# Kernel tuning notes

Measured on AMD Instinct MI355X. Metric: run time of the kernel, lower is better.

## Reference

```python
import math
import jax
import jax.numpy as jnp
from jax import lax
import numpy as np

D_MODEL = 1024
BATCH = 8
SEQ = 4096
DEPTH = 2

HEAD_DIM = 64
D_FF = 2816
ROPE_THETA = 10000.0
NORM_EPS = 1e-6
NEG_INF = -1e30

A_HEADS = 4
A_VDIM = 2 * HEAD_DIM
A_OUT = A_HEADS * A_VDIM
A_QBLOCK = 128
A_SIZES = (2 * A_HEADS * HEAD_DIM, 2 * A_HEADS * HEAD_DIM, A_OUT)
A_COLS = sum(A_SIZES)

B_HEADS = 8
B_DIM = B_HEADS * HEAD_DIM
B_W_RANK = 64
B_A_RANK = 64
B_G_RANK = 128
B_GN_EPS = 64e-5
B_SIZES = (B_DIM, B_DIM, B_DIM, B_W_RANK, B_A_RANK, B_G_RANK)
B_COLS = sum(B_SIZES)
AB_COLS = A_COLS + B_COLS

C_HEADS = 8
C_KV_GROUPS = 2
C_HPG = C_HEADS // C_KV_GROUPS
C_OUT = C_HEADS * HEAD_DIM
C_KVW = C_KV_GROUPS * HEAD_DIM
CMP_BLOCK = 32
CMP_STRIDE = 16
CMP_HIDDEN = 256
SLC_BLOCK = 64
N_SELECT = 16
WINDOW = 512
C_QBLOCK = 64
FORCE_BONUS = 1e4
C_SIZES = (C_OUT, C_KVW, C_KVW, C_KVW, C_KVW, C_KVW, C_KVW, 3 * C_HEADS)
C_COLS = sum(C_SIZES)

D_HEADS = 4
D_QK = 64
D_V = 128
D_OUT = D_HEADS * D_V
D_CHUNK = 64
D_CONV = 4
D_SIZES = (D_HEADS * D_QK, D_HEADS * D_QK, D_OUT, D_HEADS, D_HEADS, D_OUT)
D_COLS = sum(D_SIZES)
CD_COLS = C_COLS + D_COLS


def rmsnorm(x, w, eps=NORM_EPS):
    xf = x.astype(jnp.float32)
    y = xf * lax.rsqrt(jnp.mean(xf * xf, axis=-1, keepdims=True) + eps)
    return (y * w.astype(jnp.float32)).astype(x.dtype)


def split_cols(p, sizes):
    return jnp.split(p, [int(c) for c in np.cumsum(sizes)[:-1]], axis=-1)


def rope_tables(pos):
    inv = jnp.asarray(ROPE_THETA ** (-np.arange(0, HEAD_DIM, 2, dtype=np.float32) / HEAD_DIM), jnp.float32)
    ang = pos[:, None] * inv[None, :]
    ang = jnp.concatenate([ang, ang], axis=-1)
    return jnp.cos(ang), jnp.sin(ang)


def apply_rope(x, cos, sin):
    x1, x2 = jnp.split(x, 2, axis=-1)
    rot = jnp.concatenate([-x2, x1], axis=-1)
    return (x * cos + rot * sin).astype(x.dtype)


def swiglu(x, wg, wu, wd):
    return (jax.nn.silu(x @ wg) * (x @ wu)) @ wd


def lambda_init(layer):
    return 0.8 - 0.6 * math.exp(-0.3 * layer)


def diff_attention(qa, ka, va, lam, subln_w, lam_init, cos, sin):
    B, T, _ = qa.shape
    q = apply_rope(qa.reshape(B, T, A_HEADS, 2, HEAD_DIM).transpose(0, 2, 3, 1, 4), cos, sin) * (HEAD_DIM ** -0.5)
    k = apply_rope(ka.reshape(B, T, A_HEADS, 2, HEAD_DIM).transpose(0, 2, 3, 1, 4), cos, sin)
    v = va.reshape(B, T, A_HEADS, A_VDIM).transpose(0, 2, 1, 3)
    lam32 = lam.astype(jnp.float32)
    lam_full = jnp.exp(jnp.sum(lam32[0] * lam32[1])) - jnp.exp(jnp.sum(lam32[2] * lam32[3])) + lam_init
    nb = T // A_QBLOCK
    qb = q.reshape(B, A_HEADS, 2, nb, A_QBLOCK, HEAD_DIM).transpose(3, 0, 1, 2, 4, 5)
    kpos = jnp.arange(T)

    def block(args):
        qi, i = args
        s = jnp.einsum('bhcqd,bhckd->bhcqk', qi, k).astype(jnp.float32)
        qpos = i * A_QBLOCK + jnp.arange(A_QBLOCK)
        mask = kpos[None, :] <= qpos[:, None]
        p = jax.nn.softmax(jnp.where(mask, s, NEG_INF), axis=-1)
        attn = p[:, :, 0] - lam_full * p[:, :, 1]
        return jnp.einsum('bhqk,bhke->bhqe', attn.astype(v.dtype), v)

    o = lax.map(block, (qb, jnp.arange(nb)))
    o = o.transpose(1, 0, 3, 2, 4).reshape(B, T, A_HEADS, A_VDIM)
    o = rmsnorm(o, subln_w) * (1.0 - lam_init)
    return o.reshape(B, T, A_OUT)


def rwkv7_time_mix(p, mu, w0, w2, a0, a2, g2, k_k, k_a, r_k, ln_w, ln_b):
    B, T, _ = p.shape
    prev = jnp.pad(p[:, :-1], ((0, 0), (1, 0), (0, 0)))
    xm = p + (prev - p) * mu
    r, k, v, wl, al, gl = split_cols(xm, B_SIZES)
    w = -jax.nn.softplus(-(w0 + jnp.tanh(wl) @ w2)) - 0.5
    a = jax.nn.sigmoid(a0 + al @ a2)
    g = jax.nn.sigmoid(gl) @ g2

    def heads(z):
        return z.reshape(B, T, B_HEADS, HEAD_DIM).astype(jnp.float32)

    kk = heads(k * k_k)
    kk = kk * lax.rsqrt(jnp.sum(kk * kk, axis=-1, keepdims=True) + 1e-12)
    k = k * (1.0 + (a - 1.0) * k_a)
    r_h, k_h, v_h, a_h = heads(r), heads(k), heads(v), heads(a)
    decay = jnp.exp(-jnp.exp(heads(w)))

    def step(S, inp):
        r_t, w_t, k_t, v_t, kk_t, a_t = inp
        S = (S * w_t[:, :, None, :]
             - jnp.einsum('bhvk,bhk->bhv', S, kk_t)[..., None] * (kk_t * a_t)[:, :, None, :]
             + v_t[..., None] * k_t[:, :, None, :])
        return S, jnp.einsum('bhvk,bhk->bhv', S, r_t)

    def tm(z):
        return z.transpose(1, 0, 2, 3)

    S0 = jnp.zeros((B, B_HEADS, HEAD_DIM, HEAD_DIM), jnp.float32)
    _, y = lax.scan(step, S0, (tm(r_h), tm(decay), tm(k_h), tm(v_h), tm(kk), tm(a_h)))
    y = y.transpose(1, 0, 2, 3)
    mean = jnp.mean(y, axis=-1, keepdims=True)
    var = jnp.mean(jnp.square(y - mean), axis=-1, keepdims=True)
    y = (y - mean) * lax.rsqrt(var + B_GN_EPS) * ln_w.reshape(B_HEADS, HEAD_DIM) + ln_b.reshape(B_HEADS, HEAD_DIM)
    bonus = jnp.sum(r_h * k_h * r_k, axis=-1, keepdims=True) * v_h
    out = (y + bonus).reshape(B, T, B_DIM).astype(p.dtype)
    return out * g


def compress_blocks(z, pe, w1, w2):
    B, G, T, d = z.shape
    n_cmp = (T - CMP_BLOCK) // CMP_STRIDE + 1
    idx = CMP_STRIDE * np.arange(n_cmp)[:, None] + np.arange(CMP_BLOCK)[None, :]
    blocks = (z[:, :, idx] + pe).reshape(B, G, n_cmp, CMP_BLOCK * d)
    return jax.nn.gelu(blocks @ w1) @ w2


def selection_map(n_cmp, n_slc):
    c0 = CMP_STRIDE * np.arange(n_cmp)[:, None]
    s0 = SLC_BLOCK * np.arange(n_slc)[None, :]
    shared = np.clip(np.minimum(c0 + CMP_BLOCK, s0 + SLC_BLOCK) - np.maximum(c0, s0), 0, None)
    return jnp.asarray(shared / CMP_BLOCK, jnp.float32)


def native_sparse_attention(q, kc, vc, ks, vs, kw, vw, gate_logits,
                            pe_k, w1_k, w2_k, pe_v, w1_v, w2_v, cos, sin):
    B, T, _ = q.shape
    dt = q.dtype
    q = apply_rope(q.reshape(B, T, C_KV_GROUPS, C_HPG, HEAD_DIM).transpose(0, 2, 3, 1, 4), cos, sin) * (HEAD_DIM ** -0.5)

    def groups(z):
        return z.reshape(B, T, C_KV_GROUPS, HEAD_DIM).transpose(0, 2, 1, 3)

    kc, vc, ks, vs, kw, vw = [groups(z) for z in (kc, vc, ks, vs, kw, vw)]
    ks = apply_rope(ks, cos, sin)
    kw = apply_rope(kw, cos, sin)
    n_cmp = (T - CMP_BLOCK) // CMP_STRIDE + 1
    cmp_end = CMP_STRIDE * np.arange(n_cmp) + CMP_BLOCK - 1
    ccos, csin = rope_tables(jnp.asarray(cmp_end, jnp.float32))
    k_cmp = apply_rope(compress_blocks(kc, pe_k, w1_k, w2_k), ccos, csin)
    v_cmp = compress_blocks(vc, pe_v, w1_v, w2_v)
    n_slc = T // SLC_BLOCK
    n_sel = min(N_SELECT, n_slc)
    sel_map = selection_map(n_cmp, n_slc)
    ks_blocks = ks.reshape(B, C_KV_GROUPS, n_slc, SLC_BLOCK, HEAD_DIM)
    vs_blocks = vs.reshape(B, C_KV_GROUPS, n_slc, SLC_BLOCK, HEAD_DIM)
    kw_pad = jnp.pad(kw, ((0, 0), (0, 0), (WINDOW, 0), (0, 0)))
    vw_pad = jnp.pad(vw, ((0, 0), (0, 0), (WINDOW, 0), (0, 0)))
    gates = jax.nn.sigmoid(gate_logits).reshape(B, T, C_KV_GROUPS, C_HPG, 3).transpose(0, 2, 3, 1, 4)
    b_idx = jnp.arange(B)[:, None, None, None]
    g_idx = jnp.arange(C_KV_GROUPS)[None, :, None, None]
    blk = jnp.arange(n_slc)
    cmp_end_j = jnp.asarray(cmp_end)

    def block(i):
        s0 = i * C_QBLOCK
        t = s0 + jnp.arange(C_QBLOCK)
        qi = lax.dynamic_slice_in_dim(q, s0, C_QBLOCK, axis=3)
        mc = cmp_end_j[None, :] <= t[:, None]
        sc = jnp.einsum('bghqd,bgnd->bghqn', qi, k_cmp).astype(jnp.float32)
        pc = jnp.where(mc, jax.nn.softmax(jnp.where(mc, sc, NEG_INF), axis=-1), 0.0)
        o_cmp = jnp.einsum('bghqn,bgne->bghqe', pc.astype(dt), v_cmp)
        imp = jnp.einsum('bghqn,nj->bgqj', pc, sel_map)
        cur = t // SLC_BLOCK
        forced = (blk[None, :] == 0) | (blk[None, :] == cur[:, None]) | (blk[None, :] == cur[:, None] - 1)
        valid = blk[None, :] * SLC_BLOCK <= t[:, None]
        score = jnp.where(valid, imp + jnp.where(forced, FORCE_BONUS, 0.0), NEG_INF)
        _, sel = lax.top_k(score, n_sel)
        kg = ks_blocks[b_idx, g_idx, sel]
        vg = vs_blocks[b_idx, g_idx, sel]
        pos = sel[..., None] * SLC_BLOCK + jnp.arange(SLC_BLOCK)
        ms = (pos <= t[:, None, None])[:, :, None]
        ss = jnp.where(ms, jnp.einsum('bghqd,bgqnkd->bghqnk', qi, kg).astype(jnp.float32), NEG_INF)
        ps = jax.nn.softmax(ss.reshape(B, C_KV_GROUPS, C_HPG, C_QBLOCK, -1), axis=-1).reshape(ss.shape)
        o_slc = jnp.einsum('bghqnk,bgqnke->bghqe', ps.astype(dt), vg)
        kwi = lax.dynamic_slice_in_dim(kw_pad, s0, C_QBLOCK + WINDOW, axis=2)
        vwi = lax.dynamic_slice_in_dim(vw_pad, s0, C_QBLOCK + WINDOW, axis=2)
        wpos = s0 - WINDOW + jnp.arange(C_QBLOCK + WINDOW)
        mw = (wpos[None, :] <= t[:, None]) & (wpos[None, :] > t[:, None] - WINDOW) & (wpos[None, :] >= 0)
        sw = jnp.einsum('bghqd,bgkd->bghqk', qi, kwi).astype(jnp.float32)
        pw = jax.nn.softmax(jnp.where(mw, sw, NEG_INF), axis=-1)
        o_win = jnp.einsum('bghqk,bgke->bghqe', pw.astype(dt), vwi)
        gi = lax.dynamic_slice_in_dim(gates, s0, C_QBLOCK, axis=3)
        return gi[..., 0:1] * o_cmp + gi[..., 1:2] * o_slc + gi[..., 2:3] * o_win

    o = lax.map(block, jnp.arange(T // C_QBLOCK))
    return o.transpose(1, 0, 4, 2, 3, 5).reshape(B, T, C_OUT)


def causal_conv(x, w, b):
    K, T = w.shape[0], x.shape[1]
    xp = jnp.pad(x, ((0, 0), (K - 1, 0), (0, 0)))
    return sum(xp[:, j:j + T] * w[j] for j in range(K)) + b

# ... rest of the reference not shown
```

## Files before the change

kernel.hip:

```cpp
#include <hip/hip_runtime.h>
#include <hip/hip_cooperative_groups.h>
#include <stdint.h>
#include <cstdio>
#include <cstring>
namespace cg = cooperative_groups;

#ifndef MEGA
#define MEGA 1
#endif

typedef unsigned short bf16_t;
using bf16x8 = __attribute__((ext_vector_type(8))) short;
using f32x4 = __attribute__((ext_vector_type(4))) float;
using f32x2 = __attribute__((ext_vector_type(2))) float;

#define NTHR 256
constexpr int T_ = 4096, NB_ = 8, DM = 1024, FF = 2816, MTOK = NB_ * T_;
constexpr int LDAB = 3328, LDCD = 2944;
constexpr size_t MiB = 1048576;
constexpr size_t OFF_WGU = 0;
constexpr size_t SZ_WGU = 11 * MiB;
constexpr size_t OFF_WD = 44 * MiB;
constexpr size_t SZ_WD = 5767168;
constexpr size_t OFF_WINAB = 66 * MiB;
// ... 135 lines not shown
__device__ __forceinline__ void phase_prep(KP P, unsigned char* smraw) {
  const int tid = tidx();
  for (int v = bidx(); v < TR_EARLY; v += gridDim.x) transpose_tile(P, tr_early_tile(v), smraw);
  const int gtid = bidx() * NTHR + tid, gsz = gridDim.x * NTHR;
  float2* rope = reinterpret_cast<float2*>(P->ws + OFF_ROPE);
  for (int i = gtid; i < T_ * 32; i += gsz) {
    int t = i >> 5, d = i & 31;
    float inv = powf(10000.f, -(float)(2 * d) / 64.f);
    float ang = (float)t * inv;
    rope[i] = make_float2(cosf(ang), sinf(ang));
  }
  {
    bf16_t* w = reinterpret_cast<bf16_t*>(P->ws + OFF_WINCD) + (size_t)2848 * 1024;
    for (int i = gtid; i < 96 * 1024; i += gsz) w[i] = 0;
    bf16_t* a = reinterpret_cast<bf16_t*>(P->ws + OFF_W2K) + 64 * 256;
    bf16_t* b = reinterpret_cast<bf16_t*>(P->ws + OFF_W2V) + 64 * 256;
    for (int i = gtid; i < 64 * 256; i += gsz) { a[i] = 0; b[i] = 0; }
  }
  if (bidx() < 2) {
    const float* pe = (bidx() == 0) ? P->in[27] : P->in[30];
    const float* w1 = (bidx() == 0) ? P->in[28] : P->in[31];
    float acc = 0.f;
    for (int k = 0; k < 2048; ++k) acc += pe[k] * w1[(size_t)k * 256 + tid];
    reinterpret_cast<float*>(P->ws + OFF_BIAS1)[bidx() * 256 + tid] = acc;
  }
  if (bidx() == 2 && tid < 64) {
    const float* lam = P->in[12];
    float a = lam[tid] * lam[64 + tid], b = lam[128 + tid] * lam[192 + tid];
    for (int o = 32; o; o >>= 1) { a += __shfl_xor(a, o); b += __shfl_xor(b, o); }
    if (tid == 0) {
      float* misc = reinterpret_cast<float*>(P->ws + OFF_MISC);
      misc[0] = expf(a) - expf(b) + 0.2f;
    }
  }
  if (bidx() == 4) {
    unsigned* xb = reinterpret_cast<unsigned*>(P->ws + OFF_XBAR);
    for (int i = tid; i < 3456; i += NTHR) xb[i] = 0u;
  }
  if (bidx() == 3 && tid == 0) {
    unsigned* cnt = reinterpret_cast<unsigned*>(P->ws + OFF_MISC + 64);
    cnt[0] = 0; cnt[1] = 0; cnt[2] = 0; cnt[3] = 0;
  }
}

__device__ __forceinline__ void phase_rmsnorm(const float* __restrict__ src, const float* __restrict__ w, bf16_t* __restrict__ dst) {
  const int lane = tidx() & 63, wid = tidx() >> 6;
  for (int row = bidx() * 4 + wid; row < MTOK; row += gridDim.x * 4) {
    const float4* s4 = reinterpret_cast<const float4*>(src + (size_t)row * DM);
    float4 v[4]; float ss = 0.f;
#pragma unroll
    for (int i = 0; i < 4; ++i) { v[i] = s4[lane + 64 * i]; ss += v[i].x * v[i].x + v[i].y * v[i].y + v[i].z * v[i].z + v[i].w * v[i].w; }
    for (int o = 32; o; o >>= 1) ss += __shfl_xor(ss, o);
    float r = rsqrtf(ss * (1.f / DM) + 1e-6f);
#pragma unroll
    for (int i = 0; i < 4; ++i) {
      float4 ww = reinterpret_cast<const float4*>(w)[lane + 64 * i];
      uint2 o = pack4(v[i].x * r * ww.x, v[i].y * r * ww.y, v[i].z * r * ww.z, v[i].w * r * ww.w);
      *reinterpret_cast<uint2*>(dst + (size_t)row * DM + (lane + 64 * i) * 4) = o;
    }
  }
}
__device__ __forceinline__ void phase_finalnorm(float* __restrict__ x, const float* __restrict__ w) {
  const int lane = tidx() & 63, wid = tidx() >> 6;
  for (int row = bidx() * 4 + wid; row < MTOK; row += gridDim.x * 4) {
    float4* s4 = reinterpret_cast<float4*>(x + (size_t)row * DM);
    float4 v[4]; float ss = 0.f;
#pragma unroll
    for (int i = 0; i < 4; ++i) { v[i] = s4[lane + 64 * i]; ss += v[i].x * v[i].x + v[i].y * v[i].y + v[i].z * v[i].z + v[i].w * v[i].w; }
    for (int o = 32; o; o >>= 1) ss += __shfl_xor(ss, o);
    float r = rsqrtf(ss * (1.f / DM) + 1e-6f);
#pragma unroll
    for (int i = 0; i < 4; ++i) {
      float4 ww = reinterpret_cast<const float4*>(w)[lane + 64 * i];
      s4[lane + 64 * i] = make_float4(v[i].x * r * ww.x, v[i].y * r * ww.y, v[i].z * r * ww.z, v[i].w * r * ww.w);
    }
  }
}

struct ALoadPlain {
  const bf16_t* A; int lda;
  __device__ __forceinline__ const bf16_t* ptr(int row, int kt) const { return A + (size_t)row * lda + kt * 64; }
};
struct ALoadCmp {
  const bf16_t* p; int colbase;
  __device__ __forceinline__ const bf16_t* ptr(int row, int kt) const {
    int bg = row >> 8, n = row & 255, b = bg >> 1, g = bg & 1;
    int t = min(16 * n + kt, T_ - 1);
    return p + ((size_t)(b * T_ + t)) * LDCD + colbase + g * 64;
  }
};

__device__ __forceinline__ int swz32(int row, int chunk) { return row * 64 + ((chunk ^ ((-(row >> 2)) & 3)) << 4); }
template <class AF, class EPI>
__device__ __forceinline__ void gemm_tile(const AF& af, const bf16_t* __restrict__ Bt, int K, int tm, int tn,
                                          const EPI& epi, unsigned char* sm, bool pre_issued = false, int ntm = -1, int ntn = -1) {
  const int tid = tidx(), lane = tid & 63, wid = tid >> 6;
  const int wm = wid >> 1, wn = wid & 1, c16 = lane & 15, g = lane >> 4;
  const int lr = tid >> 2, lc = tid & 3;
  const int nk = K >> 5;
  f32x4 acc[4][8];
#pragma unroll
  for (int i = 0; i < 4; ++i)
#pragma unroll
    for (int j = 0; j < 8; ++j) acc[i][j] = f32x4{0.f, 0.f, 0.f, 0.f};
  const int gc = (lc ^ ((-(lr >> 2)) & 3)) * 8;
  const bf16_t* bp = Bt + (size_t)(tn * 128 + lr) * K + gc;
  const int row0 = tm * 256 + lr;
  typedef __attribute__((address_space(3))) unsigned* ldsp_t;
#define GLD(KT, BASE) { const int k_ = (KT); const int ko_ = (k_ & 1) * 32 + gc;                                \
    unsigned char* d_ = (BASE) + tid * 16;                                                                      \
    __builtin_amdgcn_global_load_lds((const unsigned*)(af.ptr(row0, k_ >> 1) + ko_), (ldsp_t)(d_), 16, 0, 0);             \
    __builtin_amdgcn_global_load_lds((const unsigned*)(af.ptr(row0 + 64, k_ >> 1) + ko_), (ldsp_t)(d_ + 4096), 16, 0, 0);  \
    __builtin_amdgcn_global_load_lds((const unsigned*)(af.ptr(row0 + 128, k_ >> 1) + ko_), (ldsp_t)(d_ + 8192), 16, 0, 0); \
    __builtin_amdgcn_global_load_lds((const unsigned*)(af.ptr(row0 + 192, k_ >> 1) + ko_), (ldsp_t)(d_ + 12288), 16, 0, 0);\
    __builtin_amdgcn_global_load_lds((const unsigned*)(bp + k_ * 32), (ldsp_t)(d_ + 16384), 16, 0, 0);                    \
    __builtin_amdgcn_global_load_lds((const unsigned*)(bp + (size_t)64 * K + k_ * 32), (ldsp_t)(d_ + 20480), 16, 0, 0); }
#define CMP(BASE) { const unsigned char* sA_ = (BASE); const unsigned char* sB_ = sA_ + 16384;                 \
    bf16x8 wf[4], xf[8];                                                                                        \
    _Pragma("unroll") for (int i = 0; i < 4; ++i) wf[i] = *reinterpret_cast<const bf16x8*>(sB_ + swz32(wn * 64 + i * 16 + c16, g));   \
    _Pragma("unroll") for (int i = 0; i < 8; ++i) xf[i] = *reinterpret_cast<const bf16x8*>(sA_ + swz32(wm * 128 + i * 16 + c16, g));  \
    __builtin_amdgcn_s_setprio(1);                                                                              \
    _Pragma("unroll") for (int mi = 0; mi < 4; ++mi)                                                            \
      _Pragma("unroll") for (int ni = 0; ni < 8; ++ni) acc[mi][ni] = MFMA(wf[mi], xf[ni], acc[mi][ni]);         \
    __builtin_amdgcn_s_setprio(0); }
  if (!pre_issued) { GLD(0, sm) }
  asm volatile("s_waitcnt vmcnt(0)" ::: "memory");
  __syncthreads();
  for (int kt = 0; kt < nk; kt += 2) {
    GLD(kt + 1, sm + 24576)
    CMP(sm)
    asm volatile("s_waitcnt vmcnt(0)" ::: "memory");
    __syncthreads();
    if (kt + 2 < nk) { GLD(kt + 2, sm) }
    CMP(sm + 24576)
    asm volatile("s_waitcnt vmcnt(0)" ::: "memory");
    __syncthreads();
  }
#undef GLD
#undef CMP
  if (ntm >= 0) {
    const bf16_t* nbp = Bt + (size_t)(ntn * 128 + lr) * K + gc;
    const int nrow0 = ntm * 256 + lr;
    unsigned char* d_ = sm + tid * 16;
    __builtin_amdgcn_global_load_lds((const unsigned*)(af.ptr(nrow0, 0) + gc), (ldsp_t)(d_), 16, 0, 0);
    __builtin_amdgcn_global_load_lds((const unsigned*)(af.ptr(nrow0 + 64, 0) + gc), (ldsp_t)(d_ + 4096), 16, 0, 0);
    __builtin_amdgcn_global_load_lds((const unsigned*)(af.ptr(nrow0 + 128, 0) + gc), (ldsp_t)(d_ + 8192), 16, 0, 0);
    __builtin_amdgcn_global_load_lds((const unsigned*)(af.ptr(nrow0 + 192, 0) + gc), (ldsp_t)(d_ + 12288), 16, 0, 0);
    __builtin_amdgcn_global_load_lds((const unsigned*)(nbp), (ldsp_t)(d_ + 16384), 16, 0, 0);
    __builtin_amdgcn_global_load_lds((const unsigned*)(nbp + (size_t)64 * K), (ldsp_t)(d_ + 20480), 16, 0, 0);
  }
#pragma unroll
  for (int hf = 0; hf < 2; ++hf) {
    __builtin_amdgcn_sched_barrier(0);
    f32x4 sub[4][4];
#pragma unroll
    for (int mi = 0; mi < 4; ++mi)
#pragma unroll
      for (int ni = 0; ni < 4; ++ni) sub[mi][ni] = acc[mi][hf * 4 + ni];
    epi(sub, tm * 256 + wm * 128 + hf * 64, tn * 128 + wn * 64, lane);
  }
}

template <class AF, class EPI>
__device__ __forceinline__ void gemm_phase(const AF& af, const bf16_t* Bt, int K, int ntm, int ntn, const EPI& epi, unsigned char* sm) {
  const int total = ntm * ntn;
  bool pre = false;
  for (int i = bidx(); i < total; i += gridDim.x) {
    int x = i & 7, j = i >> 3;
    int grp = j / (8 * ntn), r = j - grp * 8 * ntn;
    int tn = r >> 3, tml = grp * 8 + (r & 7);
    int tm = tml * 8 + x;
    int i2 = i + gridDim.x, ntm2 = -1, ntn2 = -1;
    if (i2 < total) {
      int x2 = i2 & 7, j2 = i2 >> 3;
      int grp2 = j2 / (8 * ntn), r2 = j2 - grp2 * 8 * ntn;
      ntn2 = r2 >> 3; ntm2 = (grp2 * 8 + (r2 & 7)) * 8 + x2;
    }
    gemm_tile(af, Bt, K, tm, tn, epi, sm, pre, ntm2, ntn2);
    pre = (ntm2 >= 0);
  }
}

struct EpiGateUp {
  bf16_t* hid;
  __device__ __forceinline__ void operator()(f32x4 (&acc)[4][4], int tb, int cb, int lane) const {
    const int c16 = lane & 15, g = lane >> 4;
#pragma unroll
    for (int mi = 0; mi < 2; ++mi)
#pragma unroll
      for (int ni = 0; ni < 4; ++ni) {
        float h[4];
#pragma unroll
        for (int j = 0; j < 4; ++j) { float gg = acc[mi][ni][j], uu = acc[mi + 2][ni][j]; h[j] = gg / (1.f + __expf(-gg)) * uu; }
        int f = (cb >> 6) * 32 + mi * 16 + g * 4;
        int tok = tb + ni * 16 + c16;
        *reinterpret_cast<uint2*>(hid + (size_t)tok * FF + f) = pack4(h[0], h[1], h[2], h[3]);
      }
  }
};
struct EpiResid {
  const float* src; float* dst; float alpha;
  __device__ __forceinline__ void operator()(f32x4 (&acc)[4][4], int tb, int cb, int lane) const {
    const int c16 = lane & 15, g = lane >> 4;
#pragma unroll
    for (int mi = 0; mi < 4; ++mi) {
#pragma unroll
      for (int ni = 0; ni < 4; ++ni) {
        size_t o = (size_t)(tb + ni * 16 + c16) * DM + cb + mi * 16 + g * 4;
        float4 s = *reinterpret_cast<const float4*>(src + o);
        *reinterpret_cast<float4*>(dst + o) = make_float4(s.x + alpha * acc[mi][ni][0], s.y + alpha * acc[mi][ni][1],
                                                          s.z + alpha * acc[mi][ni][2], s.w + alpha * acc[mi][ni][3]);
      }
    }
  }
};
__device__ __forceinline__ void rope_wave(f32x4 (&acc)[4][4], int tb, int lane, const float2* rope, float scale) {
  const int c16 = lane & 15, g = lane >> 4;
#pragma unroll
  for (int ni = 0; ni < 4; ++ni) {
    int t = (tb + ni * 16 + c16) & (T_ - 1);
#pragma unroll
    for (int mi = 0; mi < 2; ++mi)
#pragma unroll
      for (int j = 0; j < 4; ++j) {
        float2 cs = rope[t * 32 + mi * 16 + g * 4 + j];
        float x1 = acc[mi][ni][j], x2 = acc[mi + 2][ni][j];
        acc[mi][ni][j] = (x1 * cs.x - x2 * cs.y) * scale;
        acc[mi + 2][ni][j] = (x2 * cs.x + x1 * cs.y) * scale;
      }
  }
}
__device__ __forceinline__ void store_p(f32x4 (&acc)[4][4], int tb, int cb, int lane, bf16_t* p, int ld) {
  const int c16 = lane & 15, g = lane >> 4;
#pragma unroll
  for (int mi = 0; mi < 4; ++mi)
#pragma unroll
    for (int ni = 0; ni < 4; ++ni)
      *reinterpret_cast<uint2*>(p + (size_t)(tb + ni * 16 + c16) * ld + cb + mi * 16 + g * 4) =
          pack4(acc[mi][ni][0], acc[mi][ni][1], acc[mi][ni][2], acc[mi][ni][3]);
}
__device__ __forceinline__ void store_vt(f32x4 (&acc)[4][4], int tb, int lane, bf16_t* vt, int ebase) {
  const int c16 = lane & 15, g = lane >> 4;
#pragma unroll
  for (int ni = 0; ni < 4; ++ni) {
    int t = (tb + ni * 16 + c16) & (T_ - 1);
#pragma unroll
    for (int mi = 0; mi < 4; ++mi)
#pragma unroll
      for (int j = 0; j < 4; ++j) vt[(size_t)(ebase + mi * 16 + g * 4 + j) * T_ + t] = f2bf(acc[mi][ni][j]);
  }
}
struct EpiWinAB {
  bf16_t* p; bf16_t* vta; const float2* rope;
  __device__ __forceinline__ void operator()(f32x4 (&acc)[4][4], int tb, int cb, int lane) const {
    if (cb < 1024) rope_wave(acc, tb, lane, rope, cb < 512 ? 0.125f * 1.4426950408889634f : 1.f);
    store_p(acc, tb, cb, lane, p, LDAB);
    if (cb >= 1024 && cb < 1536) {
      int b = tb >> 12;
      store_vt(acc, tb, lane, vta + (size_t)b * 512 * T_, cb - 1024);
    }
  }
};
struct EpiWinCD {
  bf16_t* p; bf16_t* vts; bf16_t* vtw; const float2* rope;
  __device__ __forceinline__ void operator()(f32x4 (&acc)[4][4], int tb, int cb, int lane) const {
    if (cb < 512) rope_wave(acc, tb, lane, rope, 0.125f * 1.4426950408889634f);
    else if ((cb >= 768 && cb < 896) || (cb >= 1024 && cb < 1152)) rope_wave(acc, tb, lane, rope, 1.f);
    store_p(acc, tb, cb, lane, p, LDCD);
    int b = tb >> 12;
    if (cb >= 896 && cb < 1024) store_vt(acc, tb, lane, vts + (size_t)b * 128 * T_, cb - 896);
    if (cb >= 1152 && cb < 1280) store_vt(acc, tb, lane, vtw + (size_t)b * 128 * T_, cb - 1152);
  }
};
struct EpiCmp1 {
  bf16_t* hid; const float* bias;
  __device__ __forceinline__ void operator()(f32x4 (&acc)[4][4], int tb, int cb, int lane) const {
    const int c16 = lane & 15, g = lane >> 4;
#pragma unroll
    for (int mi = 0; mi < 4; ++mi) {
      int c = cb + mi * 16 + g * 4;
      float4 bb = *reinterpret_cast<const float4*>(bias + c);
      float bv[4] = {bb.x, bb.y, bb.z, bb.w};
#pragma unroll
      for (int ni = 0; ni < 4; ++ni) {
        float h[4];
#pragma unroll
        for (int j = 0; j < 4; ++j) {
          float x = acc[mi][ni][j] + bv[j];
          float u = 0.7978845608028654f * (x + 0.044715f * x * x * x);
          h[j] = 0.5f * x * (1.f + tanhf(u));
        }
        *reinterpret_cast<uint2*>(hid + (size_t)(tb + ni * 16 + c16) * 256 + c) = pack4(h[0], h[1], h[2], h[3]);
      }
    }
  }
};
__device__ __forceinline__ void phase_cmp2(KP P, const float2* rope) {
  const int tid = tidx(), lane = tid & 63, wid = tid >> 6, c16 = lane & 15, g = lane >> 4;
  for (int task = bidx() * 4 + wid; task < 512; task += gridDim.x * 4) {
    const int kv = task >> 8, R0 = (task & 255) * 16;
    const bf16_t* hid = reinterpret_cast<const bf16_t*>(P->ws + (kv ? OFF_HIDV : OFF_HIDK));
    const bf16_t* w2 = reinterpret_cast<const bf16_t*>(P->ws + (kv ? OFF_W2V : OFF_W2K));
    f32x4 acc[4];
#pragma unroll
    for (int mi = 0; mi < 4; ++mi) acc[mi] = f32x4{0.f, 0.f, 0.f, 0.f};
#pragma unroll
    for (int ks = 0; ks < 8; ++ks) {
      bf16x8 xf = u4frag(*reinterpret_cast<const uint4*>(hid + (size_t)(R0 + c16) * 256 + ks * 32 + g * 8));
#pragma unroll
      for (int mi = 0; mi < 4; ++mi) {
        bf16x8 wf = u4frag(*reinterpret_cast<const uint4*>(w2 + (size_t)(mi * 16 + c16) * 256 + ks * 32 + g * 8));
        acc[mi] = MFMA(wf, xf, acc[mi]);
      }
    }
    const int R = R0 + c16, bg = R >> 8, n = R & 255;
    if (kv == 0) {
      bf16_t* dst = reinterpret_cast<bf16_t*>(P->ws + OFF_KCMP);
      int pos = min(16 * n + 31, T_ - 1);
#pragma unroll
      for (int mi = 0; mi < 2; ++mi)
#pragma unroll
        for (int j = 0; j < 4; ++j) {
          float2 cs = rope[pos * 32 + mi * 16 + g * 4 + j];
          float x1 = acc[mi][j], x2 = acc[mi + 2][j];
          acc[mi][j] = x1 * cs.x - x2 * cs.y;
          acc[mi + 2][j] = x2 * cs.x + x1 * cs.y;
        }
#pragma unroll
      for (int mi = 0; mi < 4; ++mi)
        *reinterpret_cast<uint2*>(dst + ((size_t)bg * 256 + n) * 64 + mi * 16 + g * 4) = pack4(acc[mi][0], acc[mi][1], acc[mi][2], acc[mi][3]);
    } else {
      bf16_t* dst = reinterpret_cast<bf16_t*>(P->ws + OFF_VCMPT);
#pragma unroll
      for (int mi = 0; mi < 4; ++mi)
#pragma unroll
        for (int j = 0; j < 4; ++j) dst[((size_t)bg * 64 + mi * 16 + g * 4 + j) * 256 + n] = f2bf(acc[mi][j]);
    }
  }
}

template <int EM, class MaskF>
__device__ __forceinline__ void flash_tile(f32x4 (&O)[EM][2], float (&m)[2], float (&l)[2], const bf16x8 (&qf)[2][2],
                                           const unsigned char* Ks, const unsigned char* Vs, bool domask, bool first, int lane,
                                           const MaskF& valid) {
  const int c16 = lane & 15, g = lane >> 4;
  f32x4 S[4][2];
#pragma unroll
  for (int mi = 0; mi < 4; ++mi) {
    S[mi][0] = f32x4{-m[0], -m[0], -m[0], -m[0]}; S[mi][1] = f32x4{-m[1], -m[1], -m[1], -m[1]};
#pragma unroll
    for (int ks = 0; ks < 2; ++ks) {
      bf16x8 kf = ldsfrag(Ks, mi * 16 + c16, ks * 4 + g);
      S[mi][0] = MFMA(kf, qf[0][ks], S[mi][0]);
      S[mi][1] = MFMA(kf, qf[1][ks], S[mi][1]);
    }
  }
  if (domask) {
#pragma unroll
    for (int mi = 0; mi < 4; ++mi)
#pragma unroll
      for (int ni = 0; ni < 2; ++ni)
#pragma unroll
        for (int j = 0; j < 4; ++j)
          if (!valid(mi * 16 + g * 4 + j, ni)) S[mi][ni][j] = -1e30f;
  }
  float mx[2];
#pragma unroll
  for (int ni = 0; ni < 2; ++ni) {
    float v = -1e30f;
#pragma unroll
    for (int mi = 0; mi < 4; ++mi)
#pragma unroll
      for (int j = 0; j < 4; ++j) v = fmaxf(v, S[mi][ni][j]);
    mx[ni] = v;
  }
  if (__any(first || mx[0] > 8.f || mx[1] > 8.f)) {
#pragma unroll
    for (int ni = 0; ni < 2; ++ni) {
      float v = mx[ni];
      v = fmaxf(v, __shfl_xor(v, 16));
      v = fmaxf(v, __shfl_xor(v, 32));
      float delta = (v > -1e29f) ? (first ? v : fmaxf(v, 0.f)) : 0.f;
      float al = ex2(-delta);
      m[ni] += delta;
      l[ni] *= al;
#pragma unroll
      for (int me = 0; me < EM; ++me) { O[me][ni][0] *= al; O[me][ni][1] *= al; O[me][ni][2] *= al; O[me][ni][3] *= al; }
#pragma unroll
      for (int mi = 0; mi < 4; ++mi) { S[mi][ni][0] -= delta; S[mi][ni][1] -= delta; S[mi][ni][2] -= delta; S[mi][ni][3] -= delta; }
    }
  }
// ... 890 lines not shown
struct XcdBarrier { unsigned x, nloc, nx; };
__device__ __forceinline__ void xcd_barrier_complete(unsigned* bar, unsigned x, unsigned& nloc, unsigned& nx) {
  const unsigned G = gridDim.x;
  unsigned sum, cnt, mine, sp = 0u;
  for (;;) {
    sum = 0u; cnt = 0u; mine = 0u;
#pragma unroll
    for (unsigned j = 0; j < 16; ++j) { const unsigned c = xb_ld(&bar[XB_XCNT(j)]); sum += c; cnt += (c > 0u) ? 1u : 0u; mine = (j == x) ? c : mine; }
    if (sum == G) break;
    __builtin_amdgcn_s_sleep(1);
    if ((++sp & 255u) == 0u) { if (xb_ld(&bar[XB_TMO])) break; if (sp > XB_SPIN_CAP) { atomicAdd(&bar[XB_TMO], 1u); break; } }
  }
  nloc = mine > 0u ? mine : 1u; nx = cnt > 0u ? cnt : 1u;
}
__device__ __forceinline__ void xcd_barrier(XcdBarrier& b, KP kpp) {
  asm volatile("s_waitcnt vmcnt(0)" ::: "memory");
  __syncthreads();
  if (threadIdx.x == 0) {
    unsigned* bar = reinterpret_cast<unsigned*>(kp_launder(kpp)->ws + OFF_XBAR);
    __builtin_amdgcn_s_waitcnt(0);
    if (b.nloc == 0u) xcd_barrier_complete(bar, b.x, b.nloc, b.nx);
    const unsigned nloc = b.nloc, nx = b.nx;
    const unsigned old = xb_add(&bar[XB_XSUB(b.x)], 1u);
    const unsigned gen = old / nloc;
    if (old + 1u == (gen + 1u) * nloc) {
      __builtin_amdgcn_fence(__ATOMIC_RELEASE, "agent");
      asm volatile("s_waitcnt vmcnt(0)" ::: "memory");
      const unsigned og = xb_add(&bar[XB_TOP], 1u);
      const unsigned tg = og / nx;
      if (og + 1u == (tg + 1u) * nx) xb_add(&bar[XB_TOPGEN], 1u);
      else XB_SPIN(xb_ld(&bar[XB_TOPGEN]) == tg, bar);
      __builtin_amdgcn_fence(__ATOMIC_ACQUIRE, "agent");
      xb_add(&bar[XB_XGEN(b.x)], 1u);
      asm volatile("s_waitcnt vmcnt(0)" ::: "memory");
    } else {
      XB_SPIN(xb_ld(&bar[XB_XGEN(b.x)]) == gen, bar);
      __builtin_amdgcn_fence(__ATOMIC_ACQUIRE, "agent");
      asm volatile("s_waitcnt vmcnt(0)" ::: "memory");
    }
  }
  __syncthreads();
}

constexpr int NPHASE = 24;
enum { OP_RWKVPOST = 13, OP_MLSTMPOST = 14, OP_PREP = 0, OP_FNORM, OP_GATEUP, OP_DOWN, OP_MNORM, OP_WINAB, OP_MIXAB, OP_WOUT, OP_WINCD, OP_CMP1, OP_CMP2, OP_MIXCD, OP_FINAL };
template <int op>
__device__ __forceinline__ void run_op(KP P, const int f, unsigned char* sm) {
  unsigned char* ws = P->ws;
  bf16_t* xn = reinterpret_cast<bf16_t*>(ws + OFF_A);
  bf16_t* bufB = reinterpret_cast<bf16_t*>(ws + OFF_B);
  const float2* rope = reinterpret_cast<const float2*>(ws + OFF_ROPE);
  float* xres = P->out;
  switch (op) {
    case OP_PREP: phase_prep(P, sm); break;
    case OP_FNORM: {
      int layer = f >> 1; bool bsel = f & 1;
      const float* src = (f == 0) ? P->in[0] : xres;
      phase_rmsnorm(src, (bsel ? P->in[6] : P->in[1]) + layer * DM, xn);
    } break;
    case OP_GATEUP: {
      ALoadPlain al{xn, DM};
      EpiGateUp ep{bufB};
      gemm_phase(al, reinterpret_cast<const bf16_t*>(ws + OFF_WGU + f * SZ_WGU), DM, MTOK / 256, 44, ep, sm);
    } break;
    case OP_DOWN: {
      ALoadPlain al{bufB, FF};
      EpiResid ep{(f == 0) ? P->in[0] : xres, xres, 0.5f};
      gemm_phase(al, reinterpret_cast<const bf16_t*>(ws + OFF_WD + f * SZ_WD), FF, MTOK / 256, 8, ep, sm);
    } break;
    case OP_MNORM: phase_rmsnorm(xres, P->in[5] + f * DM, xn); break;
    case OP_WINAB: { ALoadPlain al{xn, DM}; EpiWinAB ep{bufB, reinterpret_cast<bf16_t*>(ws + OFF_C), rope};
              gemm_phase(al, reinterpret_cast<const bf16_t*>(ws + OFF_WINAB), DM, MTOK / 256, 26, ep, sm); } break;
    case OP_MIXAB: phase_mixAB(P, sm); break;
    case OP_RWKVPOST:
      for (int task = bidx(); task < 1024; task += gridDim.x) rwkv_work<1>(P, task >> 4, 0, (task & 15) * 256, (task & 15) * 256 + 256, sm);
      break;
    case OP_WOUT: { ALoadPlain al{xn, DM}; EpiResid ep{xres, xres, 1.f};
              gemm_phase(al, reinterpret_cast<const bf16_t*>(ws + (f ? OFF_WOUTCD : OFF_WOUTAB)), DM, MTOK / 256, 8, ep, sm); } break;
    case OP_WINCD: { ALoadPlain al{xn, DM};
               EpiWinCD ep{bufB, reinterpret_cast<bf16_t*>(ws + OFF_VTS), reinterpret_cast<bf16_t*>(ws + OFF_VTW), rope};
               gemm_phase(al, reinterpret_cast<const bf16_t*>(ws + OFF_WINCD), DM, MTOK / 256, 23, ep, sm); } break;
    case OP_CMP1: {
      const float* bias = reinterpret_cast<const float*>(ws + OFF_BIAS1);
      for (int i = bidx(); i < 64; i += gridDim.x) {
        int kv = i >> 5, r = i & 31, tm = r >> 1, tn = r & 1;
        ALoadCmp al{bufB, kv ? 640 : 512};
        EpiCmp1 ep{reinterpret_cast<bf16_t*>(ws + (kv ? OFF_HIDV : OFF_HIDK)), bias + kv * 256};
        gemm_tile(al, reinterpret_cast<const bf16_t*>(ws + (kv ? OFF_W1V : OFF_W1K)), 2048, tm, tn, ep, sm);
      }
    } break;
    case OP_CMP2: {
      phase_cmp2(P, rope);
    } break;
    case OP_MIXCD: phase_mixCD(P, sm); break;
    case OP_FINAL: phase_finalnorm(xres, P->in[38]); break;
    case OP_MLSTMPOST: phase_mlstm_post(P); break;
  }
}

#if MEGA
#define GSYNC xcd_barrier(xb, kp)
__global__ void __launch_bounds__(NTHR, 2) mega_kernel(Params P) {
  __shared__ __attribute__((aligned(16))) unsigned char sm[65536];
  cg::grid_group grid = cg::this_grid();
  KP kp = (KP)__builtin_amdgcn_kernarg_segment_ptr();
  run_op<OP_PREP>(kp_launder(kp), 0, sm);
  run_op<OP_FNORM>(kp_launder(kp), 0, sm);
  grid.sync();
  XcdBarrier xb;
  xb.x = xb_xcc_id(); xb.nloc = 0u; xb.nx = 0u;
  if (threadIdx.x == 0) (void)xb_add(&reinterpret_cast<unsigned*>(kp->ws + OFF_XBAR)[XB_XCNT(xb.x)], 1u);
  run_op<OP_GATEUP>(kp_launder(kp), 0, sm); GSYNC;
  run_op<OP_DOWN>(kp_launder(kp), 0, sm); GSYNC;
  run_op<OP_MNORM>(kp_launder(kp), 0, sm); GSYNC;
  run_op<OP_WINAB>(kp_launder(kp), 0, sm); GSYNC;
  run_op<OP_MIXAB>(kp_launder(kp), 0, sm); GSYNC;
  run_op<OP_RWKVPOST>(kp_launder(kp), 0, sm); GSYNC;
  run_op<OP_WOUT>(kp_launder(kp), 0, sm); GSYNC;
  run_op<OP_FNORM>(kp_launder(kp), 1, sm); GSYNC;
  run_op<OP_GATEUP>(kp_launder(kp), 1, sm); GSYNC;
  run_op<OP_DOWN>(kp_launder(kp), 1, sm); GSYNC;
  run_op<OP_FNORM>(kp_launder(kp), 2, sm); GSYNC;
  run_op<OP_GATEUP>(kp_launder(kp), 2, sm); GSYNC;
  run_op<OP_DOWN>(kp_launder(kp), 2, sm); GSYNC;
  run_op<OP_MNORM>(kp_launder(kp), 1, sm); GSYNC;
  run_op<OP_WINCD>(kp_launder(kp), 0, sm); GSYNC;
  run_op<OP_CMP1>(kp_launder(kp), 0, sm); GSYNC;
  run_op<OP_CMP2>(kp_launder(kp), 0, sm); GSYNC;
  run_op<OP_MIXCD>(kp_launder(kp), 0, sm); GSYNC;
  run_op<OP_MLSTMPOST>(kp_launder(kp), 0, sm); GSYNC;
  run_op<OP_WOUT>(kp_launder(kp), 1, sm); GSYNC;
  run_op<OP_FNORM>(kp_launder(kp), 3, sm); GSYNC;
  run_op<OP_GATEUP>(kp_launder(kp), 3, sm); GSYNC;
  run_op<OP_DOWN>(kp_launder(kp), 3, sm); GSYNC;
  run_op<OP_FINAL>(kp_launder(kp), 0, sm);
}
#else
template <int OP>
__global__ void __launch_bounds__(NTHR, 2) phase_kernel(Params P, int f) {
  __shared__ __attribute__((aligned(16))) unsigned char sm[65536];
  run_op<OP>((KP)__builtin_amdgcn_kernarg_segment_ptr(), f, sm);
}
#endif

extern "C" void kernel_launch(void* const* d_in, const int* in_sizes, int n_in, void* d_out, int out_size, void* d_ws,
                              size_t ws_size, hipStream_t stream) {
  Params P;
  memset(&P, 0, sizeof(P));
  for (int i = 0; i < 39; ++i) P.in[i] = (const float*)d_in[i];
  P.out = (float*)d_out;
  P.ws = (unsigned char*)d_ws;
#if MEGA
  static int grid_blocks = 0;
  if (!grid_blocks) {
    int dev = 0, cus = 0, per_cu = 0;
    (void)hipGetDevice(&dev);
    (void)hipDeviceGetAttribute(&cus, hipDeviceAttributeMultiprocessorCount, dev);
    (void)hipOccupancyMaxActiveBlocksPerMultiprocessor(&per_cu, mega_kernel, NTHR, 0);
    if (per_cu > 2) per_cu = 2;
    if (per_cu < 1) per_cu = 1;
    grid_blocks = cus * per_cu;
  }
  void* args[] = {&P};
  hipError_t e = hipLaunchCooperativeKernel((void*)mega_kernel, dim3(grid_blocks), dim3(NTHR), args, 0, stream);
  if (e != hipSuccess) fprintf(stderr, "cooperative launch failed: %s (grid %d)\n", hipGetErrorString(e), grid_blocks);
#else
#define LP(OP, F) phase_kernel<OP><<<512, NTHR, 0, stream>>>(P, F)
  LP(OP_PREP, 0);
  for (int layer = 0; layer < 2; ++layer) {
    LP(OP_FNORM, 2 * layer); LP(OP_GATEUP, 2 * layer); LP(OP_DOWN, 2 * layer); LP(OP_MNORM, layer);
    if (layer == 0) { LP(OP_WINAB, 0); LP(OP_MIXAB, 0); LP(OP_RWKVPOST, 0); }
// ... 7 lines not shown
```

Before: 6.168 ms.

## Split-K the NSA compression MLP first GEMM across four partitions

The first compression-MLP GEMM ran as only 64 tiles with K=2048, leaving most of the grid idle. It is now split four ways along K into 256 tiles, each writing fp32 partial sums to a scratch buffer. The second stage sums the partials, adds the bias and applies GELU before its MFMA. This costs extra fp32 traffic and moves the bias/GELU work into the consumer. A sched_barrier is also added in the residual epilogue to control instruction scheduling.

```diff
diff --git a/kernel.hip b/kernel.hip
--- a/kernel.hip
+++ b/kernel.hip
@@ -241,10 +241,10 @@
   __device__ __forceinline__ const bf16_t* ptr(int row, int kt) const { return A + (size_t)row * lda + kt * 64; }
 };
 struct ALoadCmp {
-  const bf16_t* p; int colbase;
+  const bf16_t* p; int colbase; int kofs;
   __device__ __forceinline__ const bf16_t* ptr(int row, int kt) const {
     int bg = row >> 8, n = row & 255, b = bg >> 1, g = bg & 1;
-    int t = min(16 * n + kt, T_ - 1);
+    int t = min(16 * n + kt + kofs, T_ - 1);
     return p + ((size_t)(b * T_ + t)) * LDCD + colbase + g * 64;
   }
 };
@@ -252,7 +252,9 @@
 __device__ __forceinline__ int swz32(int row, int chunk) { return row * 64 + ((chunk ^ ((-(row >> 2)) & 3)) << 4); }
 template <class AF, class EPI>
 __device__ __forceinline__ void gemm_tile(const AF& af, const bf16_t* __restrict__ Bt, int K, int tm, int tn,
-                                          const EPI& epi, unsigned char* sm, bool pre_issued = false, int ntm = -1, int ntn = -1) {
+                                          const EPI& epi, unsigned char* sm, bool pre_issued = false, int ntm = -1, int ntn = -1,
+                                          int ldb_ = 0) {
+  const int ldb = ldb_ ? ldb_ : K;
   const int tid = tidx(), lane = tid & 63, wid = tid >> 6;
   const int wm = wid >> 1, wn = wid & 1, c16 = lane & 15, g = lane >> 4;
   const int lr = tid >> 2, lc = tid & 3;
@@ -263,7 +265,7 @@
 #pragma unroll
     for (int j = 0; j < 8; ++j) acc[i][j] = f32x4{0.f, 0.f, 0.f, 0.f};
   const int gc = (lc ^ ((-(lr >> 2)) & 3)) * 8;
-  const bf16_t* bp = Bt + (size_t)(tn * 128 + lr) * K + gc;
+  const bf16_t* bp = Bt + (size_t)(tn * 128 + lr) * ldb + gc;
   const int row0 = tm * 256 + lr;
   typedef __attribute__((address_space(3))) unsigned* ldsp_t;
 #define GLD(KT, BASE) { const int k_ = (KT); const int ko_ = (k_ & 1) * 32 + gc;                                \
@@ -273,7 +275,7 @@
     __builtin_amdgcn_global_load_lds((const unsigned*)(af.ptr(row0 + 128, k_ >> 1) + ko_), (ldsp_t)(d_ + 8192), 16, 0, 0); \
     __builtin_amdgcn_global_load_lds((const unsigned*)(af.ptr(row0 + 192, k_ >> 1) + ko_), (ldsp_t)(d_ + 12288), 16, 0, 0);\
     __builtin_amdgcn_global_load_lds((const unsigned*)(bp + k_ * 32), (ldsp_t)(d_ + 16384), 16, 0, 0);                    \
-    __builtin_amdgcn_global_load_lds((const unsigned*)(bp + (size_t)64 * K + k_ * 32), (ldsp_t)(d_ + 20480), 16, 0, 0); }
+    __builtin_amdgcn_global_load_lds((const unsigned*)(bp + (size_t)64 * ldb + k_ * 32), (ldsp_t)(d_ + 20480), 16, 0, 0); }
 #define CMP(BASE) { const unsigned char* sA_ = (BASE); const unsigned char* sB_ = sA_ + 16384;                 \
     bf16x8 wf[4], xf[8];                                                                                        \
     _Pragma("unroll") for (int i = 0; i < 4; ++i) wf[i] = *reinterpret_cast<const bf16x8*>(sB_ + swz32(wn * 64 + i * 16 + c16, g));   \
@@ -298,7 +300,7 @@
 #undef GLD
 #undef CMP
   if (ntm >= 0) {
-    const bf16_t* nbp = Bt + (size_t)(ntn * 128 + lr) * K + gc;
+    const bf16_t* nbp = Bt + (size_t)(ntn * 128 + lr) * ldb + gc;
     const int nrow0 = ntm * 256 + lr;
     unsigned char* d_ = sm + tid * 16;
     __builtin_amdgcn_global_load_lds((const unsigned*)(af.ptr(nrow0, 0) + gc), (ldsp_t)(d_), 16, 0, 0);
@@ -306,7 +308,7 @@
     __builtin_amdgcn_global_load_lds((const unsigned*)(af.ptr(nrow0 + 128, 0) + gc), (ldsp_t)(d_ + 8192), 16, 0, 0);
     __builtin_amdgcn_global_load_lds((const unsigned*)(af.ptr(nrow0 + 192, 0) + gc), (ldsp_t)(d_ + 12288), 16, 0, 0);
     __builtin_amdgcn_global_load_lds((const unsigned*)(nbp), (ldsp_t)(d_ + 16384), 16, 0, 0);
-    __builtin_amdgcn_global_load_lds((const unsigned*)(nbp + (size_t)64 * K), (ldsp_t)(d_ + 20480), 16, 0, 0);
+    __builtin_amdgcn_global_load_lds((const unsigned*)(nbp + (size_t)64 * ldb), (ldsp_t)(d_ + 20480), 16, 0, 0);
   }
 #pragma unroll
   for (int hf = 0; hf < 2; ++hf) {
@@ -363,6 +365,7 @@
     const int c16 = lane & 15, g = lane >> 4;
 #pragma unroll
     for (int mi = 0; mi < 4; ++mi) {
+      __builtin_amdgcn_sched_barrier(0);
 #pragma unroll
       for (int ni = 0; ni < 4; ++ni) {
         size_t o = (size_t)(tb + ni * 16 + c16) * DM + cb + mi * 16 + g * 4;
@@ -454,18 +457,49 @@
     }
   }
 };
+struct EpiCmp1P {
+  float* part;
+  __device__ __forceinline__ void operator()(f32x4 (&acc)[4][4], int tb, int cb, int lane) const {
+    const int c16 = lane & 15, g = lane >> 4;
+#pragma unroll
+    for (int mi = 0; mi < 4; ++mi)
+#pragma unroll
+      for (int ni = 0; ni < 4; ++ni)
+        *reinterpret_cast<float4*>(part + (size_t)(tb + ni * 16 + c16) * 256 + cb + mi * 16 + g * 4) =
+            make_float4(acc[mi][ni][0], acc[mi][ni][1], acc[mi][ni][2], acc[mi][ni][3]);
+  }
+};
 __device__ __forceinline__ void phase_cmp2(KP P, const float2* rope) {
   const int tid = tidx(), lane = tid & 63, wid = tid >> 6, c16 = lane & 15, g = lane >> 4;
   for (int task = bidx() * 4 + wid; task < 512; task += gridDim.x * 4) {
     const int kv = task >> 8, R0 = (task & 255) * 16;
-    const bf16_t* hid = reinterpret_cast<const bf16_t*>(P->ws + (kv ? OFF_HIDV : OFF_HIDK));
+    const float* part = reinterpret_cast<const float*>(P->ws + OFF_Y) + (size_t)kv * 4 * 4096 * 256;
+    const float* bias = reinterpret_cast<const float*>(P->ws + OFF_BIAS1) + kv * 256;
     const bf16_t* w2 = reinterpret_cast<const bf16_t*>(P->ws + (kv ? OFF_W2V : OFF_W2K));
     f32x4 acc[4];
 #pragma unroll
     for (int mi = 0; mi < 4; ++mi) acc[mi] = f32x4{0.f, 0.f, 0.f, 0.f};
 #pragma unroll
     for (int ks = 0; ks < 8; ++ks) {
-      bf16x8 xf = u4frag(*reinterpret_cast<const uint4*>(hid + (size_t)(R0 + c16) * 256 + ks * 32 + g * 8));
+      bf16x8 xf;
+      {
+        const int c0 = ks * 32 + g * 8;
+        float x[8];
+        float4 b0 = *reinterpret_cast<const float4*>(bias + c0), b1 = *reinterpret_cast<const float4*>(bias + c0 + 4);
+        x[0] = b0.x; x[1] = b0.y; x[2] = b0.z; x[3] = b0.w; x[4] = b1.x; x[5] = b1.y; x[6] = b1.z; x[7] = b1.w;
+#pragma unroll
+        for (int sp = 0; sp < 4; ++sp) {
+          const float* pr = part + ((size_t)sp * 4096 + R0 + c16) * 256 + c0;
+          float4 p0 = *reinterpret_cast<const float4*>(pr), p1 = *reinterpret_cast<const float4*>(pr + 4);
+          x[0] += p0.x; x[1] += p0.y; x[2] += p0.z; x[3] += p0.w; x[4] += p1.x; x[5] += p1.y; x[6] += p1.z; x[7] += p1.w;
+        }
+#pragma unroll
+        for (int e = 0; e < 8; ++e) {
+          float u = 0.7978845608028654f * (x[e] + 0.044715f * x[e] * x[e] * x[e]);
+          x[e] = 0.5f * x[e] * (1.f + tanhf(u));
+        }
+        xf = u4frag(make_uint4(pack2(x[0], x[1]), pack2(x[2], x[3]), pack2(x[4], x[5]), pack2(x[6], x[7])));
+      }
 #pragma unroll
       for (int mi = 0; mi < 4; ++mi) {
         bf16x8 wf = u4frag(*reinterpret_cast<const uint4*>(w2 + (size_t)(mi * 16 + c16) * 256 + ks * 32 + g * 8));
@@ -1522,11 +1556,12 @@
                gemm_phase(al, reinterpret_cast<const bf16_t*>(ws + OFF_WINCD), DM, MTOK / 256, 23, ep, sm); } break;
     case OP_CMP1: {
       const float* bias = reinterpret_cast<const float*>(ws + OFF_BIAS1);
-      for (int i = bidx(); i < 64; i += gridDim.x) {
-        int kv = i >> 5, r = i & 31, tm = r >> 1, tn = r & 1;
-        ALoadCmp al{bufB, kv ? 640 : 512};
-        EpiCmp1 ep{reinterpret_cast<bf16_t*>(ws + (kv ? OFF_HIDV : OFF_HIDK)), bias + kv * 256};
-        gemm_tile(al, reinterpret_cast<const bf16_t*>(ws + (kv ? OFF_W1V : OFF_W1K)), 2048, tm, tn, ep, sm);
+      (void)bias;
+      for (int i = bidx(); i < 256; i += gridDim.x) {
+        int kv = i >> 7, sp = (i >> 5) & 3, r = i & 31, tm = r >> 1, tn = r & 1;
+        ALoadCmp al{bufB, kv ? 640 : 512, sp * 8};
+        EpiCmp1P ep{reinterpret_cast<float*>(ws + OFF_Y) + ((size_t)(kv * 4 + sp) * 4096) * 256};
+        gemm_tile(al, reinterpret_cast<const bf16_t*>(ws + (kv ? OFF_W1V : OFF_W1K)) + sp * 512, 512, tm, tn, ep, sm, false, -1, -1, 2048);
       }
     } break;
     case OP_CMP2: {
```

New measurement: 6.116 ms. Within noise of the previous version (-0.8%).
